# Kernel optimization log

Hardware: AMD Instinct MI355X
Metric: run time of the kernel (lower is better)

## Reference

```python
import jax, jax.numpy as jnp
from jax import lax
import numpy as np

D_MODEL = 1024
BATCH = 4
SEQ = 8192
DEPTH = 2

RMS_EPS = 1e-6
LN_EPS = 1e-5
N_EVEN = (DEPTH + 1) // 2
N_ODD = DEPTH // 2

GLA_WIDTH = D_MODEL // 2
GLA_HEADS = 4
GLA_DK = GLA_WIDTH // 2 // GLA_HEADS
GLA_DV = GLA_WIDTH // GLA_HEADS
GLA_KEY = GLA_HEADS * GLA_DK
GLA_GATE_RANK = 16
GLA_TAU = 16.0
GLA_CHUNK = 64
SGU_WIDTH = D_MODEL - GLA_WIDTH
SGU_GROUPS = 4
SGU_GROUP_DIM = SGU_WIDTH // SGU_GROUPS
SGU_CHUNK = 128
EVEN_SPLITS = (GLA_KEY, GLA_KEY, GLA_WIDTH, GLA_WIDTH, GLA_GATE_RANK, SGU_WIDTH, SGU_WIDTH)
EVEN_IN = sum(EVEN_SPLITS)

RWKV_WIDTH = D_MODEL // 2
RWKV_HEAD = 64
RWKV_HEADS = RWKV_WIDTH // RWKV_HEAD
RWKV_DECAY_RANK = 32
RWKV_AAA_RANK = 32
RWKV_GATE_RANK = 96
RWKV_GN_EPS = 64e-5
RWKV_SPLITS = (RWKV_WIDTH, RWKV_WIDTH, RWKV_WIDTH, RWKV_DECAY_RANK, RWKV_AAA_RANK, RWKV_GATE_RANK)
RWKV_IN = sum(RWKV_SPLITS)
CONV_WIDTH = D_MODEL - RWKV_WIDTH
CONV_KERNEL = 31
ODD_IN = RWKV_IN + 2 * CONV_WIDTH

D_FF = 4 * D_MODEL


def _split(h, sizes):
    idx = [int(i) for i in np.cumsum(sizes)[:-1]]
    return jnp.split(h, idx, axis=-1)


def _rmsnorm(x, g):
    xf = x.astype(jnp.float32)
    y = xf * lax.rsqrt(jnp.mean(xf * xf, axis=-1, keepdims=True) + RMS_EPS)
    return (y * g.astype(jnp.float32)).astype(x.dtype)


def _layernorm(x, g, b, eps):
    mu = jnp.mean(x, axis=-1, keepdims=True)
    var = jnp.mean(jnp.square(x - mu), axis=-1, keepdims=True)
    return (x - mu) * lax.rsqrt(var + eps) * g.astype(jnp.float32) + b.astype(jnp.float32)


def _token_shift(x):
    return jnp.pad(x[:, :-1], ((0, 0), (1, 0), (0, 0)))


def _gla(q, k, v, g, alpha_lr, w_alpha2, b_alpha, gn_gain):
    B, T, _ = q.shape
    N = T // GLA_CHUNK
    log_a = jax.nn.log_sigmoid(alpha_lr @ w_alpha2.astype(jnp.float32) + b_alpha.astype(jnp.float32)) / GLA_TAU

    def heads(t, d):
        return t.reshape(B, N, GLA_CHUNK, GLA_HEADS, d).transpose(0, 3, 1, 2, 4)

    qh = heads(q, GLA_DK) * (GLA_DK ** -0.5)
    kh = heads(k, GLA_DK)
    vh = heads(v, GLA_DV)
    b = jnp.cumsum(heads(log_a, GLA_DK), axis=3)
    b_last = b[:, :, :, -1:, :]
    q_dec = qh * jnp.exp(b)
    k_dec = kh * jnp.exp(-b)
    k_state = kh * jnp.exp(b_last - b)
    mask = jnp.tril(jnp.ones((GLA_CHUNK, GLA_CHUNK), dtype=bool))
    att = jnp.where(mask, jnp.einsum('bhncd,bhnsd->bhncs', q_dec, k_dec), 0.0)
    o_intra = jnp.einsum('bhncs,bhnsv->bhncv', att, vh)

    def step(S, inp):
        qd, ks, vv, dl = inp
        o = jnp.einsum('bhcd,bhdv->bhcv', qd, S)
        S = S * dl[..., None] + jnp.einsum('bhcd,bhcv->bhdv', ks, vv)
        return S, o

    xs = (jnp.moveaxis(q_dec, 2, 0), jnp.moveaxis(k_state, 2, 0), jnp.moveaxis(vh, 2, 0),
          jnp.moveaxis(jnp.exp(b_last[:, :, :, 0, :]), 2, 0))
    S0 = jnp.zeros((B, GLA_HEADS, GLA_DK, GLA_DV), jnp.float32)
    _, o_inter = lax.scan(step, S0, xs)
    o = o_intra + jnp.moveaxis(o_inter, 0, 2)
    o = o * lax.rsqrt(jnp.mean(o * o, axis=-1, keepdims=True) + RMS_EPS)
    o = o.transpose(0, 2, 3, 1, 4).reshape(B, T, GLA_WIDTH) * gn_gain.astype(jnp.float32)
    return o * jax.nn.silu(g)


def _sgu(u, sv, ln_g, ln_b, w_s, b_s):
    B, T, _ = u.shape
    N = T // SGU_CHUNK
    u = jax.nn.gelu(u)
    sv = _layernorm(jax.nn.gelu(sv), ln_g, ln_b, LN_EPS)
    vh = sv.reshape(B, N, SGU_CHUNK, SGU_GROUPS, SGU_GROUP_DIM)
    mask = jnp.tril(jnp.ones((SGU_CHUNK, SGU_CHUNK), dtype=bool))
    w = jnp.where(mask[None], w_s.astype(jnp.float32), 0.0)
    s = jnp.einsum('gts,bnsgc->bntgc', w, vh) + b_s.astype(jnp.float32).T[:, :, None]
    return u * s.reshape(B, T, SGU_WIDTH)


def _rwkv7_scan(r, w, k, v, kk, a):
    B, T, H, N = r.shape

    def step(S, inp):
        r_t, w_t, k_t, v_t, kk_t, a_t = inp
        sa = -jnp.einsum('bhvk,bhk->bhv', S, kk_t)
        S = (S * w_t[:, :, None, :] + sa[..., None] * (kk_t * a_t)[:, :, None, :]
             + v_t[..., None] * k_t[:, :, None, :])
        return S, jnp.einsum('bhvk,bhk->bhv', S, r_t)

    xs = tuple(jnp.moveaxis(t, 1, 0) for t in (r, w, k, v, kk, a))
    _, y = lax.scan(step, jnp.zeros((B, H, N, N), jnp.float32), xs)
    return jnp.moveaxis(y, 0, 1)


def _rwkv7(h, mu, w0, w2, a0, a2, g2, k_k, k_a, r_k, gn_g, gn_b):
    B, T, _ = h.shape
    f32 = jnp.float32
    h = h + (_token_shift(h) - h) * mu.astype(f32)
    r, k, v, xw, xa, xg = _split(h, RWKV_SPLITS)
    wlog = -jax.nn.softplus(-(w0.astype(f32) + jnp.tanh(xw) @ w2.astype(f32))) - 0.5
    decay = jnp.exp(-jnp.exp(wlog))
    a = jax.nn.sigmoid(a0.astype(f32) + xa @ a2.astype(f32))
    g = jax.nn.sigmoid(xg) @ g2.astype(f32)
    hd = lambda t: t.reshape(B, T, RWKV_HEADS, RWKV_HEAD)
    kk = hd(k * k_k.astype(f32))
    kk = kk / jnp.maximum(jnp.sqrt(jnp.sum(kk * kk, axis=-1, keepdims=True)), 1e-12)
    k = k * (1.0 + (a - 1.0) * k_a.astype(f32))
    rh, kh, vh = hd(r), hd(k), hd(v)
    y = _rwkv7_scan(rh, hd(decay), kh, vh, kk, hd(a))
    mu_y = jnp.mean(y, axis=-1, keepdims=True)
    var_y = jnp.mean(jnp.square(y - mu_y), axis=-1, keepdims=True)
    y = ((y - mu_y) * lax.rsqrt(var_y + RWKV_GN_EPS)).reshape(B, T, RWKV_WIDTH)
    y = y * gn_g.astype(f32) + gn_b.astype(f32)
    bonus = jnp.sum(rh * kh * r_k.astype(f32), axis=-1, keepdims=True) * vh
    y = y + bonus.reshape(B, T, RWKV_WIDTH)
    return y * g


def _conformer_conv(h, conv_w, conv_b, ln_g, ln_b):
    a, gate = _split(h, (CONV_WIDTH, CONV_WIDTH))
    z = a * jax.nn.sigmoid(gate)
    z = jnp.pad(z, ((0, 0), (CONV_KERNEL - 1, 0), (0, 0)))
    y = lax.conv_general_dilated(z, conv_w.astype(jnp.float32)[:, None, :], window_strides=(1,),
                                 padding='VALID', dimension_numbers=('NWC', 'WIO', 'NWC'),
                                 feature_group_count=CONV_WIDTH)
    y = y + conv_b.astype(jnp.float32)
    return jax.nn.silu(_layernorm(y, ln_g, ln_b, LN_EPS))


def setup_inputs(seed: int = 0) -> dict:
    key = jax.random.key(seed)
    keys = jax.random.split(key, 40)
    f32 = jnp.float32
    D = D_MODEL

    def nrm(i, shape, scale):
        return scale * jax.random.normal(keys[i], shape, f32)

    def gain(i, shape):
        return 1.0 + nrm(i, shape, 0.05)

    w0_ramp = jnp.linspace(-6.5, -1.5, RWKV_WIDTH, dtype=f32)
    return {
        "x": nrm(0, (BATCH, SEQ, D), 1.0),
        "norm_mix": gain(1, (DEPTH, D)),
        "norm_ffn": gain(2, (DEPTH, D)),
        "w_up": nrm(3, (DEPTH, D, D_FF), D ** -0.5),
        "w_down": nrm(4, (DEPTH, D_FF, D), D_FF ** -0.5),
        "norm_final": gain(5, (D,)),
        "even_w_in": nrm(6, (N_EVEN, D, EVEN_IN), D ** -0.5),
        "even_w_out": nrm(7, (N_EVEN, D, D), D ** -0.5),
        "gla_w_alpha2": nrm(8, (N_EVEN, GLA_GATE_RANK, GLA_KEY), GLA_GATE_RANK ** -0.5),
        "gla_b_alpha": nrm(9, (N_EVEN, GLA_KEY), 0.5),
        "gla_norm": gain(10, (N_EVEN, GLA_WIDTH)),
        "sgu_ln_g": gain(11, (N_EVEN, SGU_WIDTH)),
        "sgu_ln_b": nrm(12, (N_EVEN, SGU_WIDTH), 0.02),
        "sgu_w": nrm(13, (N_EVEN, SGU_GROUPS, SGU_CHUNK, SGU_CHUNK), SGU_CHUNK ** -0.5),
        "sgu_b": gain(14, (N_EVEN, SGU_GROUPS, SGU_CHUNK)),
        "odd_w_in": nrm(15, (N_ODD, D, ODD_IN), D ** -0.5),
        "odd_w_out": nrm(16, (N_ODD, D, D), D ** -0.5),
        "rwkv_mu": jax.random.uniform(keys[17], (N_ODD, RWKV_IN), f32),
        "rwkv_w0": w0_ramp[None, :] + nrm(18, (N_ODD, RWKV_WIDTH), 0.1),
        "rwkv_w2": nrm(19, (N_ODD, RWKV_DECAY_RANK, RWKV_WIDTH), 0.5 * RWKV_DECAY_RANK ** -0.5),
        "rwkv_a0": nrm(20, (N_ODD, RWKV_WIDTH), 0.1),
        "rwkv_a2": nrm(21, (N_ODD, RWKV_AAA_RANK, RWKV_WIDTH), RWKV_AAA_RANK ** -0.5),
        "rwkv_g2": nrm(22, (N_ODD, RWKV_GATE_RANK, RWKV_WIDTH), RWKV_GATE_RANK ** -0.5),
        "rwkv_k_k": 0.85 + nrm(23, (N_ODD, RWKV_WIDTH), 0.05),
        "rwkv_k_a": gain(24, (N_ODD, RWKV_WIDTH)),
        "rwkv_r_k": nrm(25, (N_ODD, RWKV_HEADS, RWKV_HEAD), 0.1),
        "rwkv_gn_g": gain(26, (N_ODD, RWKV_WIDTH)),
        "rwkv_gn_b": nrm(27, (N_ODD, RWKV_WIDTH), 0.02),
        "conv_w": nrm(28, (N_ODD, CONV_KERNEL, CONV_WIDTH), CONV_KERNEL ** -0.5),
        "conv_b": nrm(29, (N_ODD, CONV_WIDTH), 0.02),
        "conv_ln_g": gain(30, (N_ODD, CONV_WIDTH)),
        "conv_ln_b": nrm(31, (N_ODD, CONV_WIDTH), 0.02),
    }


def reference(x, norm_mix, norm_ffn, w_up, w_down, norm_final, even_w_in, even_w_out,
              gla_w_alpha2, gla_b_alpha, gla_norm, sgu_ln_g, sgu_ln_b, sgu_w, sgu_b,
              odd_w_in, odd_w_out, rwkv_mu, rwkv_w0, rwkv_w2, rwkv_a0, rwkv_a2, rwkv_g2,
              rwkv_k_k, rwkv_k_a, rwkv_r_k, rwkv_gn_g, rwkv_gn_b, conv_w, conv_b,
              conv_ln_g, conv_ln_b):
    for layer in range(DEPTH):
        j = layer // 2
        h = _rmsnorm(x, norm_mix[layer])
        if layer % 2 == 0:
            p = (h @ even_w_in[j]).astype(jnp.float32)
            q, k, v, g, alr, u, sv = _split(p, EVEN_SPLITS)
            o_a = _gla(q, k, v, g, alr, gla_w_alpha2[j], gla_b_alpha[j], gla_norm[j])
            o_b = _sgu(u, sv, sgu_ln_g[j], sgu_ln_b[j], sgu_w[j], sgu_b[j])
            m = jnp.concatenate([o_a, o_b], axis=-1).astype(x.dtype)
            x = x + m @ even_w_out[j]
        else:
            p = (h @ odd_w_in[j]).astype(jnp.float32)
            o_c = _rwkv7(p[..., :RWKV_IN], rwkv_mu[j], rwkv_w0[j], rwkv_w2[j], rwkv_a0[j],
                         rwkv_a2[j], rwkv_g2[j], rwkv_k_k[j], rwkv_k_a[j], rwkv_r_k[j],
                         rwkv_gn_g[j], rwkv_gn_b[j])
            o_d = _conformer_conv(p[..., RWKV_IN:], conv_w[j], conv_b[j], conv_ln_g[j], conv_ln_b[j])
            m = jnp.concatenate([o_c, o_d], axis=-1).astype(x.dtype)
            x = x + m @ odd_w_out[j]
        f = jnp.square(jax.nn.relu(_rmsnorm(x, norm_ffn[layer]) @ w_up[layer]))
        x = x + f @ w_down[layer]
    return _rmsnorm(x, norm_final)
```

## Files before the change

### kernel.hip

```cpp
#include <hip/hip_runtime.h>
#include <hip/hip_cooperative_groups.h>
#include <cstdio>
#include <cstdint>
#include <type_traits>
namespace cg = cooperative_groups;

#ifndef ONE_LAUNCH
#define ONE_LAUNCH 1
#endif
#ifndef REP_STAGE
#define REP_STAGE 0
#endif
#ifndef REP_SGU
#define REP_SGU 1
#endif
#ifndef REP_GLAA
#define REP_GLAA 1
#endif
#ifndef REP_CONV
#define REP_CONV 1
#endif
#ifndef REP_PREP
#define REP_PREP 1
#endif
// ... 126 lines not shown
    }
    __device__ __forceinline__ void operator()(const f32x4 (&acc)[2][2][4][2], State& st, const Unit& u, const Unit& un, bool has_next, int wr, int wc, int fr, int fq) const {
        const int row0 = u.pm * BM + wr * 64 + fr, col0 = u.pn * BM + wc * 32 + 8 * fq;
        f32x4 raw[2][4];
        if (has_next) rstd_issue(ssp, un.pm * BM + wr * 64 + fr, fq, raw);
#pragma unroll
        for (int ai = 0; ai < 2; ++ai)
#pragma unroll
            for (int m = 0; m < 4; ++m) { bf16_t* rowp = O + (size_t)(row0 + ai * HALF + m * 16) * ldc + col0; const float sc = st.rs[ai][m];
#pragma unroll
                for (int bj = 0; bj < 2; ++bj) { f32x4 v0 = acc[ai][bj][m][0] * sc, v1 = acc[ai][bj][m][1] * sc;
                    if (ACT == 1) {
#pragma unroll
                        for (int e = 0; e < 4; ++e) { const float a = fmaxf(v0[e], 0.f), b = fmaxf(v1[e], 0.f); v0[e] = a * a; v1[e] = b * b; } }
                    u32x4 w; w.x = cvt_pk_bf16(v0[0], v0[1]); w.y = cvt_pk_bf16(v0[2], v0[3]); w.z = cvt_pk_bf16(v1[0], v1[1]); w.w = cvt_pk_bf16(v1[2], v1[3]);
                    *(u32x4*)(rowp + bj * HALF) = w; } }
        if (has_next) rstd_finish(raw, st);
    }
};
template <bool BASE_F32> struct EpiRes {
    static constexpr bool PERM = true, AFTER_DRAIN = false;
    struct State {};
    const float* basef; bf16_t* X; float* ssp;
    __device__ __forceinline__ void init(State&, const Unit&, int, int, int) const {}
    __device__ __forceinline__ void operator()(const f32x4 (&acc)[2][2][4][2], State&, const Unit& u, const Unit&, bool, int wr, int wc, int fr, int fq) const {
        const int row0 = u.pm * BM + wr * 64 + fr, col0 = u.pn * BM + wc * 32 + 8 * fq;
#pragma unroll
        for (int ai = 0; ai < 2; ++ai) {
            f32x4 bf_[4][2][2]; u32x4 bb_[4][2];
#pragma unroll
            for (int m = 0; m < 4; ++m) { const size_t off = (size_t)(row0 + ai * HALF + m * 16) * D + col0;
#pragma unroll
                for (int bj = 0; bj < 2; ++bj) { if (BASE_F32) { bf_[m][bj][0] = *(const f32x4*)(basef + off + bj * HALF); bf_[m][bj][1] = *(const f32x4*)(basef + off + bj * HALF + 4); } else bb_[m][bj] = *(const u32x4*)(X + off + bj * HALF); } }
            float ssm[4];
#pragma unroll
            for (int m = 0; m < 4; ++m) { const int r = row0 + ai * HALF + m * 16; const size_t off = (size_t)r * D + col0; float ss = 0.f;
#pragma unroll
                for (int bj = 0; bj < 2; ++bj) { f32x4 b0, b1;
                    if (BASE_F32) { b0 = bf_[m][bj][0]; b1 = bf_[m][bj][1]; }
                    else { const u32x4 bw = bb_[m][bj];
                        b0 = (f32x4){bf2f(bw.x & 0xffffu), __uint_as_float(bw.x & 0xffff0000u), bf2f(bw.y & 0xffffu), __uint_as_float(bw.y & 0xffff0000u)};
                        b1 = (f32x4){bf2f(bw.z & 0xffffu), __uint_as_float(bw.z & 0xffff0000u), bf2f(bw.w & 0xffffu), __uint_as_float(bw.w & 0xffff0000u)}; }
                    const f32x4 v0 = b0 + acc[ai][bj][m][0], v1 = b1 + acc[ai][bj][m][1];
                    ss += ((v0[0] * v0[0] + v0[1] * v0[1]) + (v0[2] * v0[2] + v0[3] * v0[3])) + ((v1[0] * v1[0] + v1[1] * v1[1]) + (v1[2] * v1[2] + v1[3] * v1[3]));
                    u32x4 w; w.x = cvt_pk_bf16(v0[0], v0[1]); w.y = cvt_pk_bf16(v0[2], v0[3]); w.z = cvt_pk_bf16(v1[0], v1[1]); w.w = cvt_pk_bf16(v1[2], v1[3]);
                    *(u32x4*)(X + off + bj * HALF) = w; }
                ss += __shfl_xor(ss, 16); ss += __shfl_xor(ss, 32);
                ssm[m] = ss; }
            { const float sv = fq == 0 ? ssm[0] : fq == 1 ? ssm[1] : fq == 2 ? ssm[2] : ssm[3];
              ssp[(size_t)(row0 + ai * HALF + fq * 16) * 16 + u.pn * 4 + wc] = sv; }
        }
    }
};

template <class Epi, class Sched, bool ALIGN_EPI = false, bool SP2 = false>
__device__ __forceinline__ void gemm_phase(PG8_LAS unsigned char* lds, const int tid, const Gemm g, const Sched& S, const Epi& E) {
    const int wid = __builtin_amdgcn_readfirstlane(tid >> 6), lane = tid & 63, wr = wid >> 2, wc = wid & 3, fr = lane & 15, fq = lane >> 4;
    const int K = g.K, nt = K / BK;
    unsigned voffA[2], voffB[2];
#pragma unroll
    for (int i = 0; i < 2; ++i) { int R, C; stage_rc(tid * 16 + i * 8192, R, C); const int Rb = Epi::PERM ? ((R & ~31) + perm32(R & 31)) : R;
        voffA[i] = (unsigned)(R * K + C) * 2u; voffB[i] = (unsigned)(Rb * K + C) * 2u; }
    const size_t kstep = (size_t)(BK * 2);
    const size_t hstep = (size_t)HALF * K * 2;
    const size_t tstep = 2 * hstep;
    const unsigned ldsw = (unsigned)wid * 1024u;
    const int aoff = lds_byte(wr * 64 + fr, fq * 8), boff = lds_byte(wc * 32 + fr, fq * 8);
#define PG8_SA(b, h) (((b) * 2 + (h)) * HTB)
#define PG8_SB(b, h) ((4 + (b) * 2 + (h)) * HTB)
#define PG8_STAGE(bufoff, gbase, voff) do { _Pragma("unroll") for (int _i = 0; _i < 2; ++_i) \
        __builtin_amdgcn_global_load_lds((const unsigned*)((const char*)(gbase) + (voff)[_i]), (PG8_LAS unsigned*)(lds + (bufoff) + ldsw + _i * 8192), 16, 0, 0); } while (0)
#define PG8_LDA(dst, b, h) do { _Pragma("unroll") for (int m = 0; m < 4; ++m) _Pragma("unroll") for (int k = 0; k < 2; ++k) dst[m][k] = *(const PG8_LAS bf16x8*)(lds + PG8_SA(b, h) + aoff + m * 2048 + k * 1024); } while (0)
#define PG8_LDB(dst, b, h) do { _Pragma("unroll") for (int n = 0; n < 2; ++n) _Pragma("unroll") for (int k = 0; k < 2; ++k) dst[n][k] = *(const PG8_LAS bf16x8*)(lds + PG8_SB(b, h) + boff + n * 2048 + k * 1024); } while (0)
#define PG8_MMA(ai, bj, At, Bt) do { __builtin_amdgcn_s_setprio(1); _Pragma("unroll") for (int m = 0; m < 4; ++m) _Pragma("unroll") for (int n = 0; n < 2; ++n) _Pragma("unroll") for (int k = 0; k < 2; ++k) \
        acc[ai][bj][m][n] = __builtin_amdgcn_mfma_f32_16x16x32_bf16(Bt[n][k], At[m][k], acc[ai][bj][m][n], 0, 0, 0); __builtin_amdgcn_s_setprio(0); } while (0)
#define PG8_WAIT_V(n) asm volatile("s_waitcnt vmcnt(" #n ")" ::: "memory")
#define PG8_WAIT_L(n) asm volatile("s_waitcnt lgkmcnt(" #n ")" ::: "memory")
#define PG8_BAR __builtin_amdgcn_s_barrier()
#define PG8_SCHED __builtin_amdgcn_sched_barrier(0)
    Unit cur, nxt; int ui = 0;
    if (!S.next(0, cur)) return;
    f32x4 acc[2][2][4][2];
#pragma unroll
// ... 193 lines not shown
    for (int it = lo + gw; it < hi; it += NGW) {
        const int layer = it / PER_LAYER; int r = it % PER_LAYER;
        if (r < I_IN) { if (layer == 0) p0_transpose_item<1>(a.in[I_EVEN_W_IN], a.in[I_NORM_MIX], D, 2576, NP, (bf16_t*)(ws + WS_WIN0), scr, r, C.lane);
                        else p0_transpose_item<2>(a.in[I_ODD_W_IN], a.in[I_NORM_MIX] + D, D, 2720, NP, (bf16_t*)(ws + WS_WIN1), scr, r, C.lane); continue; } r -= I_IN;
        if (r < I_OUT) { p0_transpose_item<0>(layer == 0 ? a.in[I_EVEN_W_OUT] : a.in[I_ODD_W_OUT], nullptr, D, D, D, (bf16_t*)(ws + (layer == 0 ? WS_WOUT0 : WS_WOUT1)), scr, r, C.lane); continue; } r -= I_OUT;
        if (r < I_UP) { p0_transpose_item<0>(a.in[I_W_UP] + (size_t)layer * D * FF, a.in[I_NORM_FFN] + layer * D, D, FF, FF, (bf16_t*)(ws + (layer == 0 ? WS_WUP0 : WS_WUP1)), scr, r, C.lane); continue; } r -= I_UP;
        p0_transpose_item<0>(a.in[I_W_DOWN] + (size_t)layer * FF * D, nullptr, FF, D, D, (bf16_t*)(ws + (layer == 0 ? WS_WDN0 : WS_WDN1)), scr, r, C.lane);
    }
}
__device__ __forceinline__ void p0_prologue(const Ctx& C, CArgs& a) {
    const int gw = C.bid * NWAVES + C.wave, NGW = C.nblk * NWAVES;
    unsigned char* ws = a.ws;
    p0_weights(C, a, 0, I_IN, gw, NGW);
    { const int gt = C.bid * NTHREADS + C.tid, NGT = C.nblk * NTHREADS; float* tab = (float*)(ws + WS_TAB);
      for (int i = gt; i < 512 * 32; i += NGT) { const int c = i >> 5, j = i & 31; tab[TAB_W2T / 4 + i] = a.in[I_RWKV_W2][j * 512 + c]; tab[TAB_A2T / 4 + i] = a.in[I_RWKV_A2][j * 512 + c];
          ((bf16_t*)(ws + WS_TAB + TAB_W2TB))[i] = (bf16_t)f2bf(a.in[I_RWKV_W2][j * 512 + c]); ((bf16_t*)(ws + WS_TAB + TAB_A2TB))[i] = (bf16_t)f2bf(a.in[I_RWKV_A2][j * 512 + c]);
          tab[TAB_CWT / 4 + i] = j < 31 ? a.in[I_CONV_W][j * 512 + c] : 0.f; }
      for (int i = gt; i < 512 * 96; i += NGT) { const int c = i / 96, j = i % 96; tab[TAB_G2T / 4 + i] = a.in[I_RWKV_G2][j * 512 + c]; ((bf16_t*)(ws + WS_TAB + TAB_G2TB))[i] = (bf16_t)f2bf(a.in[I_RWKV_G2][j * 512 + c]); }
      for (int i = gt; i < 256 * 128; i += NGT) { const int n = i >> 7, k8 = i & 127; float wa[16];
#pragma unroll
          for (int j = 0; j < 16; ++j) wa[j] = a.in[I_GLA_W_ALPHA2][j * 256 + n];
          unsigned o[4];
#pragma unroll
          for (int e = 0; e < 8; ++e) { const int k = 8 * k8 + e; const f32x4* wr = (const f32x4*)(a.in[I_EVEN_W_IN] + (size_t)k * 2576 + 1536); float acc = 0.f;
#pragma unroll
              for (int j4 = 0; j4 < 4; ++j4) { const f32x4 v = wr[j4]; acc += v[0] * wa[4 * j4] + v[1] * wa[4 * j4 + 1] + v[2] * wa[4 * j4 + 2] + v[3] * wa[4 * j4 + 3]; }
              acc *= a.in[I_NORM_MIX][k];
              if (e & 1) o[e >> 1] |= f2bf(acc) << 16; else o[e >> 1] = f2bf(acc); }
          *(u32x4*)((bf16_t*)(ws + WS_WIN0) + (size_t)(2560 + n) * D + 8 * k8) = (u32x4){o[0], o[1], o[2], o[3]}; }
      for (int i = gt; i < 4 * 128 * 128; i += NGT) { const int t = (i >> 7) & 127, sx = i & 127; ((bf16_t*)(ws + WS_TAB + TAB_SGUW))[i] = (bf16_t)f2bf(sx <= t ? a.in[I_SGU_W][i] : 0.f); } }
    const float* x = a.in[I_X]; bf16_t* X = (bf16_t*)(ws + WS_X); float* SSP = (float*)(ws + WS_SSP);
    for (int m = gw; m < M; m += 2 * NGW) {
        const int m2 = m + NGW; const bool has2 = m2 < M;
        const f32x4* xr = (const f32x4*)(x + (size_t)m * D) + 2 * C.lane; const f32x4* xr2 = (const f32x4*)(x + (size_t)(has2 ? m2 : m) * D) + 2 * C.lane; f32x4 v[4], v2[4]; float s = 0.f, s2 = 0.f;
#pragma unroll
        for (int j = 0; j < 4; ++j) { v[j] = xr[128 * (j >> 1) + (j & 1)]; v2[j] = xr2[128 * (j >> 1) + (j & 1)]; }
#pragma unroll
        for (int j = 0; j < 4; ++j) { s += (v[j][0] * v[j][0] + v[j][1] * v[j][1]) + (v[j][2] * v[j][2] + v[j][3] * v[j][3]); s2 += (v2[j][0] * v2[j][0] + v2[j][1] * v2[j][1]) + (v2[j][2] * v2[j][2] + v2[j][3] * v2[j][3]); }
        s = wave_sum(s); s2 = wave_sum(s2);
        u32x4* o8 = (u32x4*)(X + (size_t)m * D) + C.lane;
#pragma unroll
        for (int j = 0; j < 2; ++j) { u32x4 w; w.x = pk2(v[2 * j][0], v[2 * j][1]); w.y = pk2(v[2 * j][2], v[2 * j][3]); w.z = pk2(v[2 * j + 1][0], v[2 * j + 1][1]); w.w = pk2(v[2 * j + 1][2], v[2 * j + 1][3]); o8[64 * j] = w; }
        if (C.lane < 16) SSP[(size_t)m * 16 + C.lane] = (C.lane == 0) ? s : 0.f;
        if (has2) { u32x4* o82 = (u32x4*)(X + (size_t)m2 * D) + C.lane;
#pragma unroll
            for (int j = 0; j < 2; ++j) { u32x4 w; w.x = pk2(v2[2 * j][0], v2[2 * j][1]); w.y = pk2(v2[2 * j][2], v2[2 * j][3]); w.z = pk2(v2[2 * j + 1][0], v2[2 * j + 1][1]); w.w = pk2(v2[2 * j + 1][2], v2[2 * j + 1][3]); o82[64 * j] = w; }
            if (C.lane < 16) SSP[(size_t)m2 * 16 + C.lane] = (C.lane == 0) ? s2 : 0.f; }
    }
}

constexpr int RP = 72;
__device__ __forceinline__ bf16x8 ldfrag(LAS unsigned char* lds, int base, int row, int col) { return *(const LAS bf16x8*)(lds + base + (row * RP + col) * 2); }
__device__ __forceinline__ bf16x8 ldfrag2(LAS unsigned char* lds, int base, int pitch, int row, int c0, int c1) {
    const u32x2 lo = *(const LAS u32x2*)(lds + base + (row * pitch + c0) * 2), hi = *(const LAS u32x2*)(lds + base + (row * pitch + c1) * 2);
    const u32x4 w = (u32x4){lo.x, lo.y, hi.x, hi.y}; return __builtin_bit_cast(bf16x8, w);
}
__device__ __forceinline__ bf16x8 ldfrag_lo(LAS unsigned char* lds, int base, int pitch, int row, int c0) {
    const u32x2 lo = *(const LAS u32x2*)(lds + base + (row * pitch + c0) * 2); const u32x4 w = (u32x4){lo.x, lo.y, 0u, 0u}; return __builtin_bit_cast(bf16x8, w);
}
__device__ __forceinline__ bf16x8 mkfrag(const f32x4 lo, const f32x4 hi) { const u32x4 w = (u32x4){pg8::cvt_pk_bf16(lo[0], lo[1]), pg8::cvt_pk_bf16(lo[2], lo[3]), pg8::cvt_pk_bf16(hi[0], hi[1]), pg8::cvt_pk_bf16(hi[2], hi[3])}; return __builtin_bit_cast(bf16x8, w); }
__device__ __forceinline__ bf16x8 mkfrag_lo(const f32x4 lo) { const u32x4 w = (u32x4){pg8::cvt_pk_bf16(lo[0], lo[1]), pg8::cvt_pk_bf16(lo[2], lo[3]), 0u, 0u}; return __builtin_bit_cast(bf16x8, w); }
#define MFMA16(a, b, c) __builtin_amdgcn_mfma_f32_16x16x32_bf16((a), (b), (c), 0, 0, 0)
#define DPP_ADD(v, ctrl) (v) += __int_as_float(__builtin_amdgcn_mov_dpp(__float_as_int(v), (ctrl), 0xF, 0xF, true))
__device__ __forceinline__ float wave_sum_dpp(float v) {
    DPP_ADD(v, 0xB1); DPP_ADD(v, 0x4E); DPP_ADD(v, 0x141); DPP_ADD(v, 0x140);
    { auto p = __builtin_amdgcn_permlane16_swap(__float_as_uint(v), __float_as_uint(v), false, false); v = __uint_as_float(p[0]) + __uint_as_float(p[1]); }
    { auto p = __builtin_amdgcn_permlane32_swap(__float_as_uint(v), __float_as_uint(v), false, false); v = __uint_as_float(p[0]) + __uint_as_float(p[1]); }
    return v;
}
constexpr int GP_ = 72;
__device__ __forceinline__ void gla_decay(const Ctx& C, CArgs& a, const bf16_t* P, int tok0, int h, LAS float* TOT, float (&bv)[8], float& total) {
    const int col = h * 64 + C.lane; const float ba = a.in[I_GLA_B_ALPHA][col];
    float z[8];
#pragma unroll
    for (int i = 0; i < 8; ++i) z[i] = ldbf(P + (size_t)(tok0 + 8 * C.wave + i) * NP + EC_Z + col);
    float pre = 0.f;
#pragma unroll
    for (int i = 0; i < 8; ++i) { pre += logsigmoidf_(z[i] + ba) * (1.0f / 16.0f); bv[i] = pre; }
    TOT[C.wave * 64 + C.lane] = pre;
// ... 435 lines not shown
            if (outp == 0 || outp == 2) {
                const int rb = outp == 0 ? L_BT : L_ARB;
                const bf16x8 b0 = ldfrag(lds, rb, 16 * mt + li, 8 * q), b1 = ldfrag(lds, rb, 16 * mt + li, 32 + 8 * q);
                bf16_t* dst = (bf16_t*)(a.ws + (outp == 0 ? WS_R_GP : WS_R_RP)) + (size_t)uid * 4096 + (16 * mt + li) * 64;
#pragma unroll
                for (int g = 0; g < 2; ++g) { f32x4 d[2];
#pragma unroll
                    for (int e = 0; e < 2; ++e) { const int nt = 2 * g + e; f32x4 c4 = (f32x4){0.f, 0.f, 0.f, 0.f};
                        c4 = MFMA16(ldfrag(lds, L_WMT, 16 * nt + li, 8 * q), b0, c4); c4 = MFMA16(ldfrag(lds, L_WMT, 16 * nt + li, 32 + 8 * q), b1, c4);
                        if (outp == 2) { const u32x2 rw = *(const LAS u32x2*)(lds + L_RT + ((16 * mt + li) * RP + 16 * nt + 4 * q) * 2);
                            d[e] = (f32x4){bf2f(rw.x & 0xffffu) - c4[0], __uint_as_float(rw.x & 0xffff0000u) - c4[1], bf2f(rw.y & 0xffffu) - c4[2], __uint_as_float(rw.y & 0xffff0000u) - c4[3]}; }
                        else d[e] = -c4; }
                    const u32x4 wv = (u32x4){pg8::cvt_pk_bf16(d[0][0], d[0][1]), pg8::cvt_pk_bf16(d[0][2], d[0][3]), pg8::cvt_pk_bf16(d[1][0], d[1][1]), pg8::cvt_pk_bf16(d[1][2], d[1][3])};
                    *(u32x4*)(dst + 32 * g + 8 * q) = wv; }
            } else {
                const int ab0 = outp == 1 ? L_BT : L_ARB, ab1 = outp == 1 ? L_KT : L_ARK;
                const bf16x8 a00 = ldfrag(lds, ab0, 16 * mt + li, 8 * q), a01 = ldfrag(lds, ab0, 16 * mt + li, 32 + 8 * q), a10 = ldfrag(lds, ab1, 16 * mt + li, 8 * q), a11 = ldfrag(lds, ab1, 16 * mt + li, 32 + 8 * q);
                u32x2* dst = (u32x2*)(a.ws + (outp == 1 ? WS_R_HADD : WS_R_Y0)) + (size_t)uid * 1024;
#pragma unroll
                for (int nt = 0; nt < 4; ++nt) { f32x4 c4 = (f32x4){0.f, 0.f, 0.f, 0.f};
                    if (outp == 1) { c4 = MFMA16(a00, ldfrag(lds, L_U0T, 16 * nt + li, 8 * q), c4); c4 = MFMA16(a01, ldfrag(lds, L_U0T, 16 * nt + li, 32 + 8 * q), c4);
                                     c4 = MFMA16(a10, ldfrag(lds, L_VT, 16 * nt + li, 8 * q), c4); c4 = MFMA16(a11, ldfrag(lds, L_VT, 16 * nt + li, 32 + 8 * q), c4); }
                    else {
                                     c4 = MFMA16(ldfrag(lds, L_U0T, 16 * nt + li, 8 * q), a00, c4); c4 = MFMA16(ldfrag(lds, L_U0T, 16 * nt + li, 32 + 8 * q), a01, c4);
                                     c4 = MFMA16(ldfrag(lds, L_VT, 16 * nt + li, 8 * q), a10, c4); c4 = MFMA16(ldfrag(lds, L_VT, 16 * nt + li, 32 + 8 * q), a11, c4); }
                    dst[(nt * 4 + mt) * 64 + C.lane] = (u32x2){pg8::cvt_pk_bf16(c4[0], c4[1]), pg8::cvt_pk_bf16(c4[2], c4[3])}; }
            } }
        { const int nt = w >> 1; u32x2* bvf = (u32x2*)((unsigned char*)a.out + OUT_R_BVF) + (size_t)uid * 1024;
#pragma unroll
          for (int mm = 0; mm < 2; ++mm) { const int mt = 2 * (w & 1) + mm; bvf[(nt * 4 + mt) * 64 + C.lane] = *(const LAS u32x2*)(lds + L_BV + ((16 * mt + li) * RP + 16 * nt + 4 * q) * 2); } }
    }
    __syncthreads();
}
constexpr int R2_SLOT = 35072, R2_OG = 0, R2_OR = 9216, R2_OH = 18432, R2_OY = 26624, R2_OC = 34816;
static_assert(4 * R2_SLOT <= LDS_BYTES - 64, "R2 ring");
__device__ __forceinline__ void rwkv_scan(const Ctx& C, CArgs& a) {
    if (C.bid >= 32) return;
    const int b = C.bid >> 3, h = C.bid & 7, q = C.lane >> 4, li = C.lane & 15, w = C.wave;
    LAS unsigned char* lds = C.lds;
    unsigned char* ws = a.ws;
    if (w >= 4) {
        const int lw = w - 4;
        const unsigned char* src[9]; unsigned ustr[9]; unsigned ldo[9]; bool act[9];
#pragma unroll
        for (int k = 0; k < 9; ++k) { int j = lw + 4 * k; if (j > 34) j = 31;
            if (j < 18) { const int isR = j >= 9, jj = j - 9 * isR, p = 64 * jj + C.lane, row = p / 9; int c16 = p % 9; if (c16 > 7) c16 = 7;
                src[k] = ws + (isR ? WS_R_RP : WS_R_GP) + row * 128 + c16 * 16; ustr[k] = 8192u; ldo[k] = (unsigned)((isR ? R2_OR : R2_OG) + jj * 1024); act[k] = true; }
            else if (j < 34) { const int isY = j >= 26, jj = j - 18 - 8 * isY;
                src[k] = ws + (isY ? WS_R_Y0 : WS_R_HADD) + jj * 1024 + C.lane * 16; ustr[k] = 8192u; ldo[k] = (unsigned)((isY ? R2_OY : R2_OH) + jj * 1024); act[k] = true; }
            else { src[k] = (const unsigned char*)a.out + OUT_R_GC + (C.lane & 15) * 16; ustr[k] = 256u; ldo[k] = (unsigned)R2_OC; act[k] = C.lane < 16; } }
#define R2_ISSUE(n_, slot_) do { const size_t uid_ = ((size_t)b << 10) | ((size_t)(n_) << 3) | (size_t)h; \
        _Pragma("unroll") for (int k = 0; k < 9; ++k) { if (act[k]) __builtin_amdgcn_global_load_lds((const unsigned*)(src[k] + uid_ * ustr[k]), (LAS unsigned*)(lds + (slot_) * R2_SLOT + ldo[k]), 16, 0, 0); } } while (0)
        R2_ISSUE(0, 0); R2_ISSUE(1, 1); R2_ISSUE(2, 2);
#pragma unroll 1
        for (int n = 0; n < 128; ++n) {
            asm volatile("s_waitcnt vmcnt(18)" ::: "memory");
            __builtin_amdgcn_s_barrier();
            const int nn = n + 3 < 128 ? n + 3 : 127;
            R2_ISSUE(nn, (n + 3) & 3);
        }
        asm volatile("s_waitcnt vmcnt(0)" ::: "memory");
#undef R2_ISSUE
        return;
    }
    const int s = w;
    u32x2* YF = (u32x2*)((unsigned char*)a.out + OUT_R_Y);
    f32x4 H[4];
#pragma unroll
    for (int mt = 0; mt < 4; ++mt) H[mt] = (f32x4){0.f, 0.f, 0.f, 0.f};
#pragma unroll 1
    for (int n = 0; n < 128; ++n) {
        __builtin_amdgcn_s_barrier();
        asm volatile("" ::: "memory");
        LAS unsigned char* sl = lds + (n & 3) * R2_SLOT;
        const bf16x8 hb0 = mkfrag(H[0], H[1]), hb1 = mkfrag(H[2], H[3]);
        const size_t uid = ((size_t)b << 10) | ((size_t)n << 3) | (size_t)h;
#pragma unroll
        for (int mt = 0; mt < 4; ++mt) {
            const bf16x8 g0 = *(const LAS bf16x8*)(sl + R2_OG + (16 * mt + li) * 144 + 16 * q), g1 = *(const LAS bf16x8*)(sl + R2_OG + (16 * mt + li) * 144 + 64 + 16 * q);
            const bf16x8 r0 = *(const LAS bf16x8*)(sl + R2_OR + (16 * mt + li) * 144 + 16 * q), r1 = *(const LAS bf16x8*)(sl + R2_OR + (16 * mt + li) * 144 + 64 + 16 * q);
            const u32x2 ha = *(const LAS u32x2*)(sl + R2_OH + ((s * 4 + mt) * 64 + C.lane) * 8), y0 = *(const LAS u32x2*)(sl + R2_OY + ((s * 4 + mt) * 64 + C.lane) * 8);
            const f32x4 gc = *(const LAS f32x4*)(sl + R2_OC + (16 * mt + 4 * q) * 4);
            f32x4 hn = gc * H[mt] + (f32x4){bf2f(ha.x & 0xffffu), __uint_as_float(ha.x & 0xffff0000u), bf2f(ha.y & 0xffffu), __uint_as_float(ha.y & 0xffff0000u)};
            hn = MFMA16(g0, hb0, hn); hn = MFMA16(g1, hb1, hn);
            f32x4 yv = (f32x4){bf2f(y0.x & 0xffffu), __uint_as_float(y0.x & 0xffff0000u), bf2f(y0.y & 0xffffu), __uint_as_float(y0.y & 0xffff0000u)};
            yv = MFMA16(hb0, r0, yv); yv = MFMA16(hb1, r1, yv);
            YF[uid * 1024 + (s * 4 + mt) * 64 + C.lane] = (u32x2){pg8::cvt_pk_bf16(yv[0], yv[1]), pg8::cvt_pk_bf16(yv[2], yv[3])};
            H[mt] = hn; }
        asm volatile("s_waitcnt lgkmcnt(0)" ::: "memory");
    }
}
__device__ __forceinline__ void rwkv_post_phase(const Ctx& C, CArgs& a) {
    LAS unsigned char* lds = C.lds; const int h = C.wave, q = C.lane >> 4, li = C.lane & 15;
    const bf16_t* P = (const bf16_t*)(a.ws + WS_P); const float* mu = a.in[I_RWKV_MU];
    LAS bf16_t* XR = (LAS bf16_t*)lds;
    LAS bf16_t* XGB = (LAS bf16_t*)(lds + 65 * 96 * 2);
    bf16x8 gf[4][3];
#pragma unroll
    for (int nt = 0; nt < 4; ++nt)
#pragma unroll
        for (int ks = 0; ks < 3; ++ks) gf[nt][ks] = *(const bf16x8*)((const bf16_t*)(a.ws + WS_TAB + TAB_G2TB) + (size_t)(h * 64 + 16 * nt + li) * 96 + 32 * ks + 8 * q);
    f32x4 gg[4], gb[4];
#pragma unroll
    for (int nt = 0; nt < 4; ++nt) { gg[nt] = *(const f32x4*)(a.in[I_RWKV_GN_G] + h * 64 + 16 * nt + 4 * q); gb[nt] = *(const f32x4*)(a.in[I_RWKV_GN_B] + h * 64 + 16 * nt + 4 * q); }
    const u32x2* YF = (const u32x2*)((const unsigned char*)a.out + OUT_R_Y); const u32x2* BVF = (const u32x2*)((const unsigned char*)a.out + OUT_R_BVF); bf16_t* MIX = (bf16_t*)(a.ws + WS_MIX);
#pragma unroll 1
    for (int u = C.bid; u < 512; u += C.nblk) {
        const size_t m0 = (size_t)u * 64; const bool seq0 = (m0 & (SEQ - 1)) == 0;
        const size_t uid = ((size_t)(u >> 7) << 10) | ((size_t)(u & 127) << 3) | (size_t)h;
        for (int i = C.tid; i < 65 * 12; i += NTHREADS) { const int j = i / 12, c8 = i % 12; u32x4 v = (u32x4){0u, 0u, 0u, 0u}; if (j > 0 || !seq0) v = *(const u32x4*)(P + (m0 - 1 + j) * NP + OC_XG + 8 * c8); *(LAS u32x4*)(XR + j * 96 + 8 * c8) = v; }
        u32x2 yf[4][4], bf[4][4];
#pragma unroll
        for (int mt = 0; mt < 4; ++mt)
#pragma unroll
// ... 62 lines not shown
#if ONE_LAUNCH
    cg::grid_group grid = cg::this_grid();
    volatile LAS unsigned* const bst = (volatile LAS unsigned*)(lds + LDS_BYTES - 64);
    if (threadIdx.x < 16) bst[threadIdx.x] = 0u;
    __syncthreads();
    if (get_args()->ph_lo < 0) grid.sync();
    (void)xcd_barrier_post((unsigned*)(get_args()->ws + WS_CTL), bst);
#define SEAM(k) do { if ((k) + 1 < hi) { XcdBarrier xb_; xb_.bar = (unsigned*)(get_args()->ws + WS_CTL); xb_.x = xb_xcc_id(); xb_.st = (volatile LAS unsigned*)(lds + LDS_BYTES - 64); xcd_barrier(xb_); } } while (0)
#else
#define SEAM(k) do { } while (0)
#endif
#define IN(k) (lo <= (k) && (k) < hi)
    if (PHK(0) && IN(0)) { const Ctx C = mk_ctx(lds); p0_prologue(C, *get_args()); SEAM(0); }
#define LAYER_BODY(layer) { \
        const int pb = 1 + 7 * layer; \
        if (PHK(1) && IN(pb)) { \
            CArgs& A = *get_args(); unsigned char* ws = A.ws; const Ctx C = mk_ctx(lds); \
            pg8::Gemm g{(const bf16_t*)(ws + WS_X), (const bf16_t*)(ws + (layer == 0 ? WS_WIN0 : WS_WIN1)), M, NP, D}; pg8::StaticOrder S; S.init(M, NP, C.nblk, C.bid); \
            pg8::EpiProj<0> E{(bf16_t*)(ws + WS_P), NP, (const float*)(ws + WS_SSP)}; \
            pg8::gemm_phase<pg8::EpiProj<0>, pg8::StaticOrder, true, true>(C.lds, C.tid, g, S, E); \
            { const int nun = (M / 256) * (NP / 256), extra = nun % C.nblk;        \
              const int nidle = extra ? C.nblk - extra : C.nblk, me = extra ? C.bid - extra : C.bid; \
              if (me >= 0) { const int lo_ = layer == 0 ? I_IN : PER_LAYER + I_IN, hi_ = layer == 0 ? PER_LAYER + I_IN : 2 * PER_LAYER; __syncthreads(); p0_weights(C, A, lo_, hi_, me * NWAVES + C.wave, nidle * NWAVES); } } \
            SEAM(pb); \
        } \
        if (IN(pb + 1)) { \
            CArgs& A = *get_args(); const Ctx C = mk_ctx(lds); \
            if (layer == 0) { if (PHK(2)) { for (int u = C.bid; u < 256; u += C.nblk) { const Ctx Cu = mk_ctx(lds); if (PHK(12)) sgu_unit(Cu, A, u); } for (int gi = C.bid; gi < 256; gi += C.nblk) gla_a_group(lds, A, gi); } } \
            else { if (PHK(3)) { u32x4 pf[5]; PrepK K; int hcur = -1; for (int u = C.bid; u < 4096; u += C.nblk) { const Ctx Cu = mk_ctx(lds); if ((u & 7) != hcur) { hcur = u & 7; prep_load_consts(Cu, A, hcur, K); prep_load_raw(Cu, A, u, K, pf); } const int nu = (u + C.nblk < 4096) ? u + C.nblk : -1; rwkv_prep_unit(Cu, A, u, (nu >= 0 && (nu & 7) == hcur) ? nu : -1, K, pf); } } } \
            SEAM(pb + 1); \
        } \
        if (IN(pb + 2)) { \
            CArgs& A = *get_args(); const Ctx C = mk_ctx(lds); \
            if (layer == 0) { } else { if (PHK(5)) { if (C.bid < 32 || C.nblk <= 32) rwkv_scan(C, A); if (C.bid >= 32 || C.nblk <= 32) { const int nb = C.nblk > 32 ? C.nblk - 32 : C.nblk; for (int u = (C.nblk > 32 ? C.bid - 32 : C.bid); u < 512; u += nb) { const Ctx Cu = mk_ctx(lds); for (int rr = 0; rr < REP_CONV; ++rr) conv_unit(Cu, A, u); } } } } \
            if (layer == 1) SEAM(pb + 2); \
        } \
        if (IN(pb + 3)) { \
            CArgs& A = *get_args(); const Ctx C = mk_ctx(lds); \
            if (layer == 0) { if (PHK(6)) for (int gi = C.bid; gi < 256; gi += C.nblk) gla_c_group(lds, A, gi); } \
            else { if (PHK(7)) rwkv_post_phase(C, A); } \
            SEAM(pb + 3); \
        } \
        if (PHK(8) && IN(pb + 4)) { \
            CArgs& A = *get_args(); unsigned char* ws = A.ws; const Ctx C = mk_ctx(lds); \
            pg8::Gemm g{(const bf16_t*)(ws + WS_MIX), (const bf16_t*)(ws + (layer == 0 ? WS_WOUT0 : WS_WOUT1)), M, D, D}; pg8::StaticOrder S; S.init(M, D, C.nblk, C.bid); \
            if (layer == 0) { pg8::EpiRes<true> E{A.in[I_X], (bf16_t*)(ws + WS_X), (float*)(ws + WS_SSP)}; pg8::gemm_phase<pg8::EpiRes<true>, pg8::StaticOrder, true, true>(C.lds, C.tid, g, S, E); } \
            else { pg8::EpiRes<false> E{nullptr, (bf16_t*)(ws + WS_X), (float*)(ws + WS_SSP)}; pg8::gemm_phase<pg8::EpiRes<false>, pg8::StaticOrder, true, true>(C.lds, C.tid, g, S, E); } \
            SEAM(pb + 4); \
        } \
        if (PHK(9) && IN(pb + 5)) { \
            CArgs& A = *get_args(); unsigned char* ws = A.ws; const Ctx C = mk_ctx(lds); \
            pg8::Gemm g{(const bf16_t*)(ws + WS_X), (const bf16_t*)(ws + (layer == 0 ? WS_WUP0 : WS_WUP1)), M, FF, D}; pg8::StaticOrder S; S.init(M, FF, C.nblk, C.bid); \
            pg8::EpiProj<1> E{(bf16_t*)(ws + WS_H), FF, (const float*)(ws + WS_SSP)}; \
            pg8::gemm_phase<pg8::EpiProj<1>, pg8::StaticOrder, true, true>(C.lds, C.tid, g, S, E); \
            SEAM(pb + 5); \
        } \
        if (PHK(10) && IN(pb + 6)) { \
            CArgs& A = *get_args(); unsigned char* ws = A.ws; const Ctx C = mk_ctx(lds); \
            pg8::Gemm g{(const bf16_t*)(ws + WS_H), (const bf16_t*)(ws + (layer == 0 ? WS_WDN0 : WS_WDN1)), M, D, FF}; pg8::StaticOrder S; S.init(M, D, C.nblk, C.bid); \
            pg8::EpiRes<false> E{nullptr, (bf16_t*)(ws + WS_X), (float*)(ws + WS_SSP)}; pg8::gemm_phase<pg8::EpiRes<false>, pg8::StaticOrder, true, true>(C.lds, C.tid, g, S, E); \
            SEAM(pb + 6); \
        } \
    }
    LAYER_BODY(0)
    LAYER_BODY(1)
#undef LAYER_BODY
    if (PHK(11) && IN(15)) { const Ctx C = mk_ctx(lds); final_norm(C, *get_args()); }
// ... 34 lines not shown
```

Measured before the change: 2.020 ms.

## Split RWKV scan across two blocks per head and deepen LDS prefetch ring

```diff
diff --git a/kernel.hip b/kernel.hip
--- a/kernel.hip
+++ b/kernel.hip
@@ -182,7 +182,6 @@
             for (int m = 0; m < 4; ++m) { const size_t off = (size_t)(row0 + ai * HALF + m * 16) * D + col0;
 #pragma unroll
                 for (int bj = 0; bj < 2; ++bj) { if (BASE_F32) { bf_[m][bj][0] = *(const f32x4*)(basef + off + bj * HALF); bf_[m][bj][1] = *(const f32x4*)(basef + off + bj * HALF + 4); } else bb_[m][bj] = *(const u32x4*)(X + off + bj * HALF); } }
-            float ssm[4];
 #pragma unroll
             for (int m = 0; m < 4; ++m) { const int r = row0 + ai * HALF + m * 16; const size_t off = (size_t)r * D + col0; float ss = 0.f;
 #pragma unroll
@@ -196,9 +195,7 @@
                     u32x4 w; w.x = cvt_pk_bf16(v0[0], v0[1]); w.y = cvt_pk_bf16(v0[2], v0[3]); w.z = cvt_pk_bf16(v1[0], v1[1]); w.w = cvt_pk_bf16(v1[2], v1[3]);
                     *(u32x4*)(X + off + bj * HALF) = w; }
                 ss += __shfl_xor(ss, 16); ss += __shfl_xor(ss, 32);
-                ssm[m] = ss; }
-            { const float sv = fq == 0 ? ssm[0] : fq == 1 ? ssm[1] : fq == 2 ? ssm[2] : ssm[3];
-              ssp[(size_t)(row0 + ai * HALF + fq * 16) * 16 + u.pn * 4 + wc] = sv; }
+                if (fq == 0) ssp[(size_t)r * 16 + u.pn * 4 + wc] = ss; }
         }
     }
 };
@@ -458,19 +455,19 @@
     const float* x = a.in[I_X]; bf16_t* X = (bf16_t*)(ws + WS_X); float* SSP = (float*)(ws + WS_SSP);
     for (int m = gw; m < M; m += 2 * NGW) {
         const int m2 = m + NGW; const bool has2 = m2 < M;
-        const f32x4* xr = (const f32x4*)(x + (size_t)m * D) + 2 * C.lane; const f32x4* xr2 = (const f32x4*)(x + (size_t)(has2 ? m2 : m) * D) + 2 * C.lane; f32x4 v[4], v2[4]; float s = 0.f, s2 = 0.f;
-#pragma unroll
-        for (int j = 0; j < 4; ++j) { v[j] = xr[128 * (j >> 1) + (j & 1)]; v2[j] = xr2[128 * (j >> 1) + (j & 1)]; }
+        const f32x4* xr = (const f32x4*)(x + (size_t)m * D) + C.lane; const f32x4* xr2 = (const f32x4*)(x + (size_t)(has2 ? m2 : m) * D) + C.lane; f32x4 v[4], v2[4]; float s = 0.f, s2 = 0.f;
+#pragma unroll
+        for (int j = 0; j < 4; ++j) { v[j] = xr[64 * j]; v2[j] = xr2[64 * j]; }
 #pragma unroll
         for (int j = 0; j < 4; ++j) { s += (v[j][0] * v[j][0] + v[j][1] * v[j][1]) + (v[j][2] * v[j][2] + v[j][3] * v[j][3]); s2 += (v2[j][0] * v2[j][0] + v2[j][1] * v2[j][1]) + (v2[j][2] * v2[j][2] + v2[j][3] * v2[j][3]); }
         s = wave_sum(s); s2 = wave_sum(s2);
-        u32x4* o8 = (u32x4*)(X + (size_t)m * D) + C.lane;
-#pragma unroll
-        for (int j = 0; j < 2; ++j) { u32x4 w; w.x = pk2(v[2 * j][0], v[2 * j][1]); w.y = pk2(v[2 * j][2], v[2 * j][3]); w.z = pk2(v[2 * j + 1][0], v[2 * j + 1][1]); w.w = pk2(v[2 * j + 1][2], v[2 * j + 1][3]); o8[64 * j] = w; }
+        u32x2* o8 = (u32x2*)(X + (size_t)m * D) + C.lane;
+#pragma unroll
+        for (int j = 0; j < 4; ++j) { u32x2 w; w.x = pk2(v[j][0], v[j][1]); w.y = pk2(v[j][2], v[j][3]); o8[64 * j] = w; }
         if (C.lane < 16) SSP[(size_t)m * 16 + C.lane] = (C.lane == 0) ? s : 0.f;
-        if (has2) { u32x4* o82 = (u32x4*)(X + (size_t)m2 * D) + C.lane;
-#pragma unroll
-            for (int j = 0; j < 2; ++j) { u32x4 w; w.x = pk2(v2[2 * j][0], v2[2 * j][1]); w.y = pk2(v2[2 * j][2], v2[2 * j][3]); w.z = pk2(v2[2 * j + 1][0], v2[2 * j + 1][1]); w.w = pk2(v2[2 * j + 1][2], v2[2 * j + 1][3]); o82[64 * j] = w; }
+        if (has2) { u32x2* o82 = (u32x2*)(X + (size_t)m2 * D) + C.lane;
+#pragma unroll
+            for (int j = 0; j < 4; ++j) { u32x2 w; w.x = pk2(v2[j][0], v2[j][1]); w.y = pk2(v2[j][2], v2[j][3]); o82[64 * j] = w; }
             if (C.lane < 16) SSP[(size_t)m2 * 16 + C.lane] = (C.lane == 0) ? s2 : 0.f; }
     }
 }
@@ -972,54 +969,69 @@
     }
     __syncthreads();
 }
-constexpr int R2_SLOT = 35072, R2_OG = 0, R2_OR = 9216, R2_OH = 18432, R2_OY = 26624, R2_OC = 34816;
-static_assert(4 * R2_SLOT <= LDS_BYTES - 64, "R2 ring");
+#ifndef R2_SPLIT
+#define R2_SPLIT 2
+#endif
+constexpr int R2_NSB = 32 * R2_SPLIT, R2_NCW = 4 / R2_SPLIT, R2_NH = 2 * R2_NCW, R2_NJ = 18 + 2 * R2_NH + 1, R2_KMAX = (R2_NJ + 3) / 4;
+constexpr int R2_OG = 0, R2_OR = 9216, R2_OH = 18432, R2_OY = R2_OH + R2_NH * 1024, R2_OC = R2_OY + R2_NH * 1024, R2_SLOT = R2_OC + 256;
+constexpr int R2_NSLOT = (LDS_BYTES - 64) / R2_SLOT < 8 ? (LDS_BYTES - 64) / R2_SLOT : 8;
+static_assert(R2_NSLOT >= 3 && (R2_NSLOT - 2) * R2_KMAX <= 63, "R2 ring");
 __device__ __forceinline__ void rwkv_scan(const Ctx& C, CArgs& a) {
-    if (C.bid >= 32) return;
-    const int b = C.bid >> 3, h = C.bid & 7, q = C.lane >> 4, li = C.lane & 15, w = C.wave;
+    if (C.bid >= R2_NSB) return;
+    const int bh = C.bid / R2_SPLIT, part = C.bid % R2_SPLIT, b = bh >> 3, h = bh & 7, q = C.lane >> 4, li = C.lane & 15, w = C.wave;
     LAS unsigned char* lds = C.lds;
     unsigned char* ws = a.ws;
     if (w >= 4) {
         const int lw = w - 4;
-        const unsigned char* src[9]; unsigned ustr[9]; unsigned ldo[9]; bool act[9];
-#pragma unroll
-        for (int k = 0; k < 9; ++k) { int j = lw + 4 * k; if (j > 34) j = 31;
+        const unsigned char* src[R2_KMAX]; unsigned ustr[R2_KMAX]; unsigned ldo[R2_KMAX]; bool act[R2_KMAX];
+#pragma unroll
+        for (int k = 0; k < R2_KMAX; ++k) { int j = lw + 4 * k; if (j >= R2_NJ) j = 18;
+            if (j >= 18 && j < 18 + 2 * R2_NH) j = (j < 18 + R2_NH) ? 18 + R2_NH * part + (j - 18) : 26 + R2_NH * part + (j - 18 - R2_NH); else if (j >= 18) j = 34;
             if (j < 18) { const int isR = j >= 9, jj = j - 9 * isR, p = 64 * jj + C.lane, row = p / 9; int c16 = p % 9; if (c16 > 7) c16 = 7;
                 src[k] = ws + (isR ? WS_R_RP : WS_R_GP) + row * 128 + c16 * 16; ustr[k] = 8192u; ldo[k] = (unsigned)((isR ? R2_OR : R2_OG) + jj * 1024); act[k] = true; }
             else if (j < 34) { const int isY = j >= 26, jj = j - 18 - 8 * isY;
-                src[k] = ws + (isY ? WS_R_Y0 : WS_R_HADD) + jj * 1024 + C.lane * 16; ustr[k] = 8192u; ldo[k] = (unsigned)((isY ? R2_OY : R2_OH) + jj * 1024); act[k] = true; }
+                src[k] = ws + (isY ? WS_R_Y0 : WS_R_HADD) + jj * 1024 + C.lane * 16; ustr[k] = 8192u; ldo[k] = (unsigned)((isY ? R2_OY : R2_OH) + (jj - R2_NH * part) * 1024); act[k] = true; }
             else { src[k] = (const unsigned char*)a.out + OUT_R_GC + (C.lane & 15) * 16; ustr[k] = 256u; ldo[k] = (unsigned)R2_OC; act[k] = C.lane < 16; } }
 #define R2_ISSUE(n_, slot_) do { const size_t uid_ = ((size_t)b << 10) | ((size_t)(n_) << 3) | (size_t)h; \
-        _Pragma("unroll") for (int k = 0; k < 9; ++k) { if (act[k]) __builtin_amdgcn_global_load_lds((const unsigned*)(src[k] + uid_ * ustr[k]), (LAS unsigned*)(lds + (slot_) * R2_SLOT + ldo[k]), 16, 0, 0); } } while (0)
-        R2_ISSUE(0, 0); R2_ISSUE(1, 1); R2_ISSUE(2, 2);
+        _Pragma("unroll") for (int k = 0; k < R2_KMAX; ++k) { if (act[k]) __builtin_amdgcn_global_load_lds((const unsigned*)(src[k] + uid_ * ustr[k]), (LAS unsigned*)(lds + (slot_) * R2_SLOT + ldo[k]), 16, 0, 0); } } while (0)
+#pragma unroll
+        for (int i = 0; i < R2_NSLOT - 1; ++i) R2_ISSUE(i, i);
+        int slot = R2_NSLOT - 1;
 #pragma unroll 1
         for (int n = 0; n < 128; ++n) {
-            asm volatile("s_waitcnt vmcnt(18)" ::: "memory");
+            asm volatile("s_waitcnt vmcnt(%0)" :: "n"((R2_NSLOT - 2) * R2_KMAX) : "memory");
             __builtin_amdgcn_s_barrier();
-            const int nn = n + 3 < 128 ? n + 3 : 127;
-            R2_ISSUE(nn, (n + 3) & 3);
+            const int nn = n + R2_NSLOT - 1 < 128 ? n + R2_NSLOT - 1 : 127;
+            R2_ISSUE(nn, slot);
+            slot = slot + 1 == R2_NSLOT ? 0 : slot + 1;
         }
         asm volatile("s_waitcnt vmcnt(0)" ::: "memory");
 #undef R2_ISSUE
         return;
     }
-    const int s = w;
+    if (w >= R2_NCW) {
+#pragma unroll 1
+        for (int n = 0; n < 128; ++n) __builtin_amdgcn_s_barrier();
+        return;
+    }
+    const int s = part * R2_NCW + w;
     u32x2* YF = (u32x2*)((unsigned char*)a.out + OUT_R_Y);
     f32x4 H[4];
 #pragma unroll
     for (int mt = 0; mt < 4; ++mt) H[mt] = (f32x4){0.f, 0.f, 0.f, 0.f};
+    int cslot = 0;
 #pragma unroll 1
     for (int n = 0; n < 128; ++n) {
         __builtin_amdgcn_s_barrier();
         asm volatile("" ::: "memory");
-        LAS unsigned char* sl = lds + (n & 3) * R2_SLOT;
+        LAS unsigned char* sl = lds + cslot * R2_SLOT; cslot = cslot + 1 == R2_NSLOT ? 0 : cslot + 1;
         const bf16x8 hb0 = mkfrag(H[0], H[1]), hb1 = mkfrag(H[2], H[3]);
         const size_t uid = ((size_t)b << 10) | ((size_t)n << 3) | (size_t)h;
 #pragma unroll
         for (int mt = 0; mt < 4; ++mt) {
             const bf16x8 g0 = *(const LAS bf16x8*)(sl + R2_OG + (16 * mt + li) * 144 + 16 * q), g1 = *(const LAS bf16x8*)(sl + R2_OG + (16 * mt + li) * 144 + 64 + 16 * q);
             const bf16x8 r0 = *(const LAS bf16x8*)(sl + R2_OR + (16 * mt + li) * 144 + 16 * q), r1 = *(const LAS bf16x8*)(sl + R2_OR + (16 * mt + li) * 144 + 64 + 16 * q);
-            const u32x2 ha = *(const LAS u32x2*)(sl + R2_OH + ((s * 4 + mt) * 64 + C.lane) * 8), y0 = *(const LAS u32x2*)(sl + R2_OY + ((s * 4 + mt) * 64 + C.lane) * 8);
+            const u32x2 ha = *(const LAS u32x2*)(sl + R2_OH + ((w * 4 + mt) * 64 + C.lane) * 8), y0 = *(const LAS u32x2*)(sl + R2_OY + ((w * 4 + mt) * 64 + C.lane) * 8);
             const f32x4 gc = *(const LAS f32x4*)(sl + R2_OC + (16 * mt + 4 * q) * 4);
             f32x4 hn = gc * H[mt] + (f32x4){bf2f(ha.x & 0xffffu), __uint_as_float(ha.x & 0xffff0000u), bf2f(ha.y & 0xffffu), __uint_as_float(ha.y & 0xffff0000u)};
             hn = MFMA16(g0, hb0, hn); hn = MFMA16(g1, hb1, hn);
@@ -1148,7 +1160,7 @@
         } \
         if (IN(pb + 2)) { \
             CArgs& A = *get_args(); const Ctx C = mk_ctx(lds); \
-            if (layer == 0) { } else { if (PHK(5)) { if (C.bid < 32 || C.nblk <= 32) rwkv_scan(C, A); if (C.bid >= 32 || C.nblk <= 32) { const int nb = C.nblk > 32 ? C.nblk - 32 : C.nblk; for (int u = (C.nblk > 32 ? C.bid - 32 : C.bid); u < 512; u += nb) { const Ctx Cu = mk_ctx(lds); for (int rr = 0; rr < REP_CONV; ++rr) conv_unit(Cu, A, u); } } } } \
+            if (layer == 0) { } else { if (PHK(5)) { if (C.bid < R2_NSB || C.nblk <= R2_NSB) rwkv_scan(C, A); if (C.bid >= R2_NSB || C.nblk <= R2_NSB) { const int nb = C.nblk > R2_NSB ? C.nblk - R2_NSB : C.nblk; for (int u = (C.nblk > R2_NSB ? C.bid - R2_NSB : C.bid); u < 512; u += nb) { const Ctx Cu = mk_ctx(lds); for (int rr = 0; rr < REP_CONV; ++rr) conv_unit(Cu, A, u); } } } } \
             if (layer == 1) SEAM(pb + 2); \
         } \
         if (IN(pb + 3)) { \
```

Measured after the change: 1.979 ms. 2.0% less time.
